# Kernel tuning notes

Measured on AMD Instinct MI355X. Metric: run time of the kernel, lower is better.

## Reference

```python
import jax
import jax.numpy as jnp
from jax import lax

D_MODEL = 2048
BATCH = 4
SEQ = 4096
DEPTH = 2

GRID_W = 64
CTX_LEN = 256
HEAD_DIM = 128
EPS = 1e-6
N_MOD = 9
N_BRANCH = 3
FFN_DIM = 256 * ((8 * D_MODEL // 3 + 255) // 256)
A_GROUPS = D_MODEL // (4 * HEAD_DIM)
A_CHUNK = 128
A_WIDTH = A_GROUPS * HEAD_DIM
B_HEADS = D_MODEL // (4 * HEAD_DIM)
B_DK = HEAD_DIM // 2
B_DV = HEAD_DIM
B_KW = B_HEADS * B_DK
B_VW = B_HEADS * B_DV
B_RANK = 16
B_TAU = 16.0
B_CHUNK = 64
C_HEADS = D_MODEL // (2 * HEAD_DIM)
C_KV_HEADS = C_HEADS // 4
C_QW = C_HEADS * HEAD_DIM
C_KVW = C_KV_HEADS * HEAD_DIM
C_WINDOW = 128
C_BLOCK = 128
ROPE_BASE = 10000.0
COL_BK = 0
COL_BV = COL_BK + B_KW
COL_CK = COL_BV + B_VW
COL_CV = COL_CK + C_KVW
CTX_STATE_COLS = COL_CV + C_KVW
COL_AU = CTX_STATE_COLS
COL_AV = COL_AU + A_WIDTH
COL_BQ = COL_AV + A_WIDTH
COL_BG = COL_BQ + B_KW
COL_CQ = COL_BG + B_VW
COL_GATE = COL_CQ + C_QW
IN_COLS = COL_GATE + N_BRANCH * D_MODEL


def rms_norm(x, gain):
    xf = x.astype(jnp.float32)
    y = xf * lax.rsqrt(jnp.mean(xf * xf, axis=-1, keepdims=True) + EPS)
    return (y * gain.astype(jnp.float32)).astype(x.dtype)


def layer_norm(x, gain):
    xf = x.astype(jnp.float32)
    mu = jnp.mean(xf, axis=-1, keepdims=True)
    var = jnp.mean(jnp.square(xf - mu), axis=-1, keepdims=True)
    return ((xf - mu) * lax.rsqrt(var + EPS) * gain.astype(jnp.float32)).astype(x.dtype)


def modulate(h, shift, scale):
    return h * (1 + scale) + shift


def swiglu(h, w_up, w_down):
    gate, val = jnp.split(h @ w_up, 2, axis=-1)
    return (jax.nn.silu(gate) * val) @ w_down


def cols(z, start, width):
    return z[..., start:start + width]


def heads(z, start, width, n, d):
    return cols(z, start, width).reshape(z.shape[0], z.shape[1], n, d)


def flip(t):
    return jnp.flip(t, axis=1)


def rope_axis(x, pos):
    half = x.shape[-1] // 2
    inv_freq = ROPE_BASE ** (-jnp.arange(half, dtype=jnp.float32) / half)
    ang = pos.astype(jnp.float32)[:, None] * inv_freq[None, :]
    cos = jnp.cos(ang)[:, None, :]
    sin = jnp.sin(ang)[:, None, :]
    xf = x.astype(jnp.float32)
    x1, x2 = xf[..., :half], xf[..., half:]
    return jnp.concatenate([x1 * cos - x2 * sin, x1 * sin + x2 * cos], axis=-1).astype(x.dtype)


def rope_2d(x):
    L = x.shape[1]
    rows = L // GRID_W
    row = jnp.repeat(jnp.arange(rows), GRID_W)
    col = jnp.tile(jnp.arange(GRID_W), rows)
    ax = x.shape[-1] // 2
    return jnp.concatenate([rope_axis(x[..., :ax], row), rope_axis(x[..., ax:], col)], axis=-1)


def chunk_spatial_gating(u, v, v_gain, w_s, b_s):
    B_, L, _ = u.shape
    u = jax.nn.gelu(u)
    v = layer_norm(jax.nn.gelu(v), v_gain)
    vr = v.reshape(B_, L // A_CHUNK, A_CHUNK, A_GROUPS, HEAD_DIM)
    mixed = jnp.einsum('gpq,bnqgd->bnpgd', w_s, vr) + b_s.T[None, None, :, :, None]
    return u * mixed.reshape(B_, L, A_WIDTH)


def gla_log_decay(h, w1, w2, bias):
    logit = ((h @ w1) @ w2 + bias).astype(jnp.float32)
    return (jax.nn.log_sigmoid(logit) / B_TAU).reshape(h.shape[0], h.shape[1], B_HEADS, B_DK)


def gla_chunked(q, k, v, g, s0):
    B_, L, H, _ = q.shape
    n = L // B_CHUNK

    def to_chunks(t):
        return t.reshape(B_, n, B_CHUNK, H, t.shape[-1]).transpose(1, 0, 3, 2, 4)

    qc, kc, vc, gc = to_chunks(q), to_chunks(k), to_chunks(v), to_chunks(g)
    bc = jnp.cumsum(gc, axis=3)
    b_last = bc[:, :, :, -1:, :]
    q_in = qc * jnp.exp(bc)
    k_in = kc * jnp.exp(-bc)
    k_out = kc * jnp.exp(b_last - bc)
    mask = jnp.tril(jnp.ones((B_CHUNK, B_CHUNK), dtype=bool))
    attn = jnp.where(mask, jnp.einsum('nbhtd,nbhsd->nbhts', q_in, k_in), 0.0)
    intra = jnp.einsum('nbhts,nbhsv->nbhtv', attn, vc)

    def step(s, inp):
        qi, ko, vi, bl = inp
        o = jnp.einsum('bhtd,bhdv->bhtv', qi, s)
        s = s * jnp.exp(bl[:, :, 0, :])[..., None] + jnp.einsum('bhsd,bhsv->bhdv', ko, vi)
        return s, o

    s_fin, inter = lax.scan(step, s0, (q_in, k_out, vc, b_last))
    o = (intra + inter).transpose(1, 0, 3, 2, 4).reshape(B_, L, H, v.shape[-1])
    return o, s_fin


def gla_final_state(k, v, g):
    b = jnp.cumsum(g, axis=1)
    w = jnp.exp(b[:, -1:] - b)
    return jnp.einsum('blhd,blhv->bhdv', k * w, v)


def gla_output(o, og, gain):
    o = rms_norm(o, gain).reshape(o.shape[0], o.shape[1], B_VW).astype(og.dtype)
    return o * jax.nn.silu(og)


def window_attention(q, k, v, k_ctx, v_ctx, sink):
    B_, L, H, D = q.shape
    KV = k.shape[2]
    G = H // KV
    nb = L // C_BLOCK
    scale = D ** -0.5
    qb = q.reshape(B_, nb, C_BLOCK, KV, G, D)
    pad = ((0, 0), (C_BLOCK, C_BLOCK), (0, 0), (0, 0))

    def band(t):
        tp = jnp.pad(t, pad).reshape(B_, nb + 2, C_BLOCK, KV, D)
        return jnp.concatenate([tp[:, :-2], tp[:, 1:-1], tp[:, 2:]], axis=2)

    kb, vb = band(k), band(v)
    s_loc = jnp.einsum('bnqkgd,bnjkd->bkgnqj', qb, kb).astype(jnp.float32) * scale
    qpos = jnp.arange(nb)[:, None] * C_BLOCK + jnp.arange(C_BLOCK)[None, :]
    kpos = jnp.arange(nb)[:, None] * C_BLOCK - C_BLOCK + jnp.arange(3 * C_BLOCK)[None, :]
    valid = ((jnp.abs(qpos[:, :, None] - kpos[:, None, :]) <= C_WINDOW)
             & (kpos[:, None, :] >= 0) & (kpos[:, None, :] < L))
    s_loc = jnp.where(valid, s_loc, -jnp.inf)
    s_ctx = jnp.einsum('bnqkgd,bjkd->bkgnqj', qb, k_ctx).astype(jnp.float32) * scale
    s_sink = jnp.broadcast_to(sink.astype(jnp.float32).reshape(KV, G)[None, :, :, None, None, None],
                              s_loc.shape[:-1] + (1,))
    p = jax.nn.softmax(jnp.concatenate([s_loc, s_ctx, s_sink], axis=-1), axis=-1)
    n_loc = 3 * C_BLOCK
    n_ctx = k_ctx.shape[1]
    o = (jnp.einsum('bkgnqj,bnjkd->bnqkgd', p[..., :n_loc].astype(v.dtype), vb)
         + jnp.einsum('bkgnqj,bjkd->bnqkgd', p[..., n_loc:n_loc + n_ctx].astype(v.dtype), v_ctx))
    return o.reshape(B_, L, H * D)


def context_attention(q, k, v, sink):
    B_, L, H, D = q.shape
    KV = k.shape[2]
    G = H // KV
    qg = q.reshape(B_, L, KV, G, D)
    s = jnp.einsum('bqkgd,bjkd->bkgqj', qg, k).astype(jnp.float32) * D ** -0.5
    s_sink = jnp.broadcast_to(sink.astype(jnp.float32).reshape(KV, G)[None, :, :, None, None],
                              s.shape[:-1] + (1,))
    p = jax.nn.softmax(jnp.concatenate([s, s_sink], axis=-1), axis=-1)[..., :-1]
    o = jnp.einsum('bkgqj,bjkd->bqkgd', p.astype(v.dtype), v)
    return o.reshape(B_, L, H * D)


def branch_merge(z, a, b, c, w_br_a, w_br_b, w_br_c, w_out):
    g_a, g_b, g_c = jnp.split(jax.nn.sigmoid(cols(z, COL_GATE, N_BRANCH * D_MODEL)), N_BRANCH, axis=-1)
    merged = g_a * (a @ w_br_a) + g_b * (b @ w_br_b) + g_c * (c @ w_br_c)
    return merged @ w_out


def token_mix(h, hc, need_ctx, w_in, a_v_gain, a_ws, a_bs, b_dw1, b_dw2, b_db, b_norm_g,
              c_q_gain, c_k_gain, c_sink, w_br_a, w_br_b, w_br_c, w_out):
    B_ = h.shape[0]
    z = h @ w_in
    zc = hc @ (w_in if need_ctx else w_in[:, :CTX_STATE_COLS])

    a_out = chunk_spatial_gating(cols(z, COL_AU, A_WIDTH), cols(z, COL_AV, A_WIDTH), a_v_gain, a_ws, a_bs)

    def gla_kvg(zz, hh):
        k = heads(zz, COL_BK, B_KW, B_HEADS, B_DK).astype(jnp.float32)
        v = heads(zz, COL_BV, B_VW, B_HEADS, B_DV).astype(jnp.float32)
        g_f = gla_log_decay(hh, b_dw1[0], b_dw2[0], b_db[0])
        g_b = gla_log_decay(hh, b_dw1[1], b_dw2[1], b_db[1])
        return k, v, g_f, g_b

    k, v, g_f, g_b = gla_kvg(z, h)
    q = heads(z, COL_BQ, B_KW, B_HEADS, B_DK).astype(jnp.float32) * B_DK ** -0.5
    kc, vc, gc_f, gc_b = gla_kvg(zc, hc)
    if need_ctx:
        qc = heads(zc, COL_BQ, B_KW, B_HEADS, B_DK).astype(jnp.float32) * B_DK ** -0.5
        zero = jnp.zeros((B_, B_HEADS, B_DK, B_DV), jnp.float32)
        oc_f, s_f = gla_chunked(qc, kc, vc, gc_f, zero)
        oc_b, s_b = gla_chunked(flip(qc), flip(kc), flip(vc), flip(gc_b), zero)
    else:
        s_f = gla_final_state(kc, vc, gc_f)
        s_b = gla_final_state(flip(kc), flip(vc), flip(gc_b))
    o_f, _ = gla_chunked(q, k, v, g_f, s_f)
    o_b, _ = gla_chunked(flip(q), flip(k), flip(v), flip(g_b), s_b)
    b_out = gla_output(o_f + flip(o_b), cols(z, COL_BG, B_VW), b_norm_g)

    def kv_heads(zz):
        kk = rms_norm(heads(zz, COL_CK, C_KVW, C_KV_HEADS, HEAD_DIM), c_k_gain)
        vv = heads(zz, COL_CV, C_KVW, C_KV_HEADS, HEAD_DIM)
        return kk, vv

    k_att, v_att = kv_heads(z)
    kc_att, vc_att = kv_heads(zc)
    q_att = rope_2d(rms_norm(heads(z, COL_CQ, C_QW, C_HEADS, HEAD_DIM), c_q_gain))
    c_out = window_attention(q_att, rope_2d(k_att), v_att, kc_att, vc_att, c_sink)

    out = branch_merge(z, a_out, b_out, c_out, w_br_a, w_br_b, w_br_c, w_out)
    if not need_ctx:
        return out, None
    ac_out = chunk_spatial_gating(cols(zc, COL_AU, A_WIDTH), cols(zc, COL_AV, A_WIDTH), a_v_gain, a_ws, a_bs)
    bc_out = gla_output(oc_f + flip(oc_b), cols(zc, COL_BG, B_VW), b_norm_g)
    qc_att = rms_norm(heads(zc, COL_CQ, C_QW, C_HEADS, HEAD_DIM), c_q_gain)
    cc_out = context_attention(qc_att, kc_att, vc_att, c_sink)
    out_c = branch_merge(zc, ac_out, bc_out, cc_out, w_br_a, w_br_b, w_br_c, w_out)
    return out, out_c


def setup_inputs(seed: int = 0) -> dict:
    key = jax.random.key(seed)
    ks = jax.random.split(key, 24)
    D = D_MODEL

    def nrm(k, shape, scale):
        return jax.random.normal(k, shape, jnp.float32) * scale

    return {
        'x': nrm(ks[0], (BATCH, SEQ, D), 1.0),
        'c': nrm(ks[1], (BATCH, D), 1.0),
# ... rest of the reference not shown
```

## Files before the change

kernel.hip:

```cpp
#include <hip/hip_runtime.h>
#include <cstdio>
#include <cstdint>

#ifndef N_LAUNCH_MODE
#define N_LAUNCH_MODE 1
#endif

#ifndef PROBE_SKIPEPI
#define PROBE_SKIPEPI 0
#endif
namespace pg8 {
#define PG8_LAS __attribute__((address_space(3)))
typedef unsigned short bf16_t;
typedef short bf16x8 __attribute__((ext_vector_type(8)));
typedef float f32x4 __attribute__((ext_vector_type(4)));
typedef unsigned u32x4 __attribute__((ext_vector_type(4)));
typedef unsigned u32x2 __attribute__((ext_vector_type(2)));
constexpr int BM = 256, BK = 64, HALF = 128, HTB = HALF * BK * 2, STAGE_BYTES = 8 * HTB, NXCD = 8, WGM = 8;

__host__ __device__ __forceinline__ int lds_byte(int r, int c) { const int st = (r >> 4) * 2 + (c >> 5), rr = r & 15, cc = c & 31, ob = rr * 64 + cc * 2; return st * 1024 + (ob ^ (((ob >> 9) & 1) << 5)); }
__host__ __device__ __forceinline__ void stage_rc(int b, int& R, int& C) { const int st = b / 1024, sb = b % 1024, swz = sb ^ (((sb >> 9) & 1) << 5); R = (st >> 1) * 16 + swz / 64; C = (st & 1) * 32 + (swz % 64) / 2; }
__host__ __device__ __forceinline__ int perm32(int rho) { const int n = rho >> 4, i = rho & 15; return 8 * (i >> 2) + 4 * n + (i & 3); }

struct Unit { int pm, pn, ks, nt; unsigned koff; };
// ... 361 lines not shown
    unsigned sum, cnt, mine, sp = 0u;
    for (;;) {
        sum = 0u; cnt = 0u; mine = 0u;
#pragma unroll
        for (unsigned j = 0; j < 16; ++j) { const unsigned c = xb_ld(&bar[XB_XCNT(j)]); sum += c; cnt += (c > 0u) ? 1u : 0u; mine = (j == x) ? c : mine; }
        if (sum == G) break;
        __builtin_amdgcn_s_sleep(1);
        if ((++sp & 255u) == 0u) { if (xb_ld(&bar[XB_TMO])) break; if (sp > XB_SPIN_CAP) { atomicAdd(&bar[XB_TMO], 1u); break; } }
    }
    nloc = mine > 0u ? mine : 1u; nx = cnt > 0u ? cnt : 1u;
}
__device__ __forceinline__ void xcd_barrier(const XcdBarrier& b) {
    asm volatile("s_waitcnt vmcnt(0)" ::: "memory");
    __syncthreads();
    if (threadIdx.x == 0) {
        unsigned* bar = b.bar;
        __builtin_amdgcn_s_waitcnt(0);
        unsigned nloc = b.st[0], nx = b.st[1];
        if (nloc == 0u) { xcd_barrier_complete(bar, b.x, nloc, nx); b.st[0] = nloc; b.st[1] = nx; }
        const unsigned old = xb_add(&bar[XB_XSUB(b.x)], 1u);
        const unsigned gen = old / nloc;
        if (old + 1u == (gen + 1u) * nloc) {
            __builtin_amdgcn_fence(__ATOMIC_RELEASE, "agent");
            asm volatile("s_waitcnt vmcnt(0)" ::: "memory");
            const unsigned og = xb_add(&bar[XB_TOP], 1u);
            const unsigned tg = og / nx;
            if (og + 1u == (tg + 1u) * nx) xb_add(&bar[XB_TOPGEN], 1u);
            else XB_SPIN(xb_ld(&bar[XB_TOPGEN]) == tg, bar);
            __builtin_amdgcn_fence(__ATOMIC_ACQUIRE, "agent");
            xb_add(&bar[XB_XGEN(b.x)], 1u);
            asm volatile("s_waitcnt vmcnt(0)" ::: "memory");
        } else {
            XB_SPIN(xb_ld(&bar[XB_XGEN(b.x)]) == gen, bar);
            __builtin_amdgcn_fence(__ATOMIC_ACQUIRE, "agent");
            asm volatile("s_waitcnt vmcnt(0)" ::: "memory");
        }
    }
    __syncthreads();
}

struct Frame {
    LAS unsigned char* lds;
    int tid, lane, wave, G, gw, ngw;
    unsigned char* ws;
};
struct Args { const float* in[24]; float* out; unsigned char* ws; int ph_lo, ph_hi; };
#define WSP(T, off) ((T*)(F.ws + (off)))
__device__ __forceinline__ bf16* wptr(const Frame& F, int l, size_t off) { return (bf16*)(F.ws + WS_W) + (size_t)l * W_LAYER_E + off; }
__device__ __forceinline__ const float* modp(const Frame& F, int l, int bidx, int k) { return (const float*)(F.ws + WS_MOD) + ((size_t)(l * 5 + bidx) * NMOD + k) * D; }

__device__ __forceinline__ int opqv(int v) { asm volatile("" : "+v"(v)); return v; }
__device__ __forceinline__ int opqs(int v) { asm volatile("" : "+s"(v)); return v; }
#define PH_IDS const int tid = opqv(F.tid), lane = tid & 63, wave = opqs(F.wave), gw = blockIdx.x * NWAVES + wave, ngw = F.G * NWAVES; (void)tid; (void)lane; (void)wave; (void)gw; (void)ngw
__device__ __forceinline__ void transpose_item(const float* W, int N, int ldk, bf16* WT, int k0, int nsrc0, int ndst0, LAS float* scr, int lane) {
    float tv[32];
#pragma unroll
    for (int i = 0; i < 32; ++i) { const int kk = 2 * i + (lane >> 5); tv[i] = W[(size_t)(k0 + kk) * N + nsrc0 + (lane & 31)]; }
#pragma unroll
    for (int i = 0; i < 32; ++i) { const int kk = 2 * i + (lane >> 5); scr[kk * 33 + (lane & 31)] = tv[i]; }
    LDS_WAIT(); asm volatile("" ::: "memory");
    const int c = lane & 7;
#pragma unroll
    for (int j = 0; j < 4; ++j) { const int n = (lane >> 3) + 8 * j; const LAS float* s = scr + (8 * c) * 33 + n;
        v4u o; o.x = pk2(s[0 * 33], s[1 * 33]); o.y = pk2(s[2 * 33], s[3 * 33]); o.z = pk2(s[4 * 33], s[5 * 33]); o.w = pk2(s[6 * 33], s[7 * 33]);
        *(v4u*)(WT + (size_t)(ndst0 + n) * ldk + k0 + 8 * c) = o; }
    LDS_WAIT(); asm volatile("" ::: "memory");
}
constexpr int I_UP = 32 * 352, I_DN = 88 * 64, I_IN = 32 * 320, I_BA = 8 * 64, I_BC = 16 * 64, I_OUT = 32 * 64;
constexpr int I_LAYER = 2 * I_UP + 2 * I_DN + I_IN + 2 * I_BA + I_BC + I_OUT;
__device__ __forceinline__ void conv_item(const Args& args, Frame& F, int l, int r, LAS float* scr, int lane) {
    const float* src; bf16* dst; int N, K; bool up = false; int ldk = 0;
    if (r < 2 * I_UP) { const int f = r / I_UP; r %= I_UP; src = args.in[7] + (size_t)(l * 2 + f) * D * 2 * FFN; dst = wptr(F, l, WO_UP + f * W_UP_E); N = 2 * FFN; K = D; up = true; }
    else if ((r -= 2 * I_UP) < 2 * I_DN) { const int f = r / I_DN; r %= I_DN; src = args.in[8] + (size_t)(l * 2 + f) * FFN * D; dst = wptr(F, l, WO_DN + f * W_DN_E); N = D; K = FFN; }
    else if ((r -= 2 * I_DN) < I_IN) { src = args.in[9] + (size_t)l * D * INC; dst = wptr(F, l, WO_IN); N = INC; K = D; }
    else if ((r -= I_IN) < I_BA) { src = args.in[20] + (size_t)l * 512 * D; dst = wptr(F, l, WO_BRA); N = D; K = 512; ldk = D; }
    else if ((r -= I_BA) < I_BA) { src = args.in[21] + (size_t)l * 512 * D; dst = wptr(F, l, WO_BRA) + 512; N = D; K = 512; ldk = D; }
    else if ((r -= I_BA) < I_BC) { src = args.in[22] + (size_t)l * 1024 * D; dst = wptr(F, l, WO_BRA) + 1024; N = D; K = 1024; ldk = D; }
    else { r -= I_BC; src = args.in[23] + (size_t)l * D * D; dst = wptr(F, l, WO_OUT); N = D; K = D; }
    const int nblk = N / 32, kb = r / nblk, nb = r % nblk, ndst0 = 32 * nb;
    int nsrc0 = ndst0;
    if (up) { const int pn = ndst0 >> 8, w = ndst0 & 255; nsrc0 = (w >> 7) * FFN + 128 * pn + (w & 127); }
    transpose_item(src, N, ldk ? ldk : K, dst, 64 * kb, nsrc0, ndst0, scr, lane);
}
__device__ __forceinline__ void conv_slot(const Args& args, Frame& F, int i0, int cnt, int j, int nj) {
    PH_IDS;
    if (j < 0 || j >= nj) return;
    LAS float* scr = (LAS float*)(F.lds + wave * 16384);
    for (int it = i0 + j * NWAVES + wave; it < i0 + cnt; it += nj * NWAVES) conv_item(args, F, 1, it, scr, lane);
    __syncthreads();
}
constexpr int CS_UP1 = 6400, CS_DN1 = 7680, CS_IN = 7680, CS_MRG = 19712, CS_UP2 = 6400, CS_ALL = CS_UP1 + CS_DN1 + CS_IN + CS_MRG + CS_UP2;
static_assert(CS_ALL <= I_LAYER, "conversion slots");
__device__ __forceinline__ void phase_prologue(const Args& args, Frame& F) {
    PH_IDS;
    LAS float* scr = (LAS float*)(F.lds + wave * 16384);
    for (int it = gw; it < I_LAYER + (I_LAYER - CS_ALL); it += ngw) { if (it < I_LAYER) conv_item(args, F, 0, it, scr, lane); else conv_item(args, F, 1, CS_ALL + (it - I_LAYER), scr, lane); }
    for (int l = 0; l < 2; ++l) {
        bf16* dst = wptr(F, l, WO_LR); const float* w1 = args.in[13] + (size_t)l * 2 * D * 16;
        for (int i = blockIdx.x * 512 + tid; i < 32 * D; i += F.G * 512) { const int n = i / D, k = i % D;
            dst[i] = (bf16)f2bf(w1[((size_t)(n >> 4) * D + k) * 16 + (n & 15)]); }
    }
    __syncthreads();
    LAS float* cact = (LAS float*)F.lds;
    LAS float* red = (LAS float*)(F.lds + 40960);
    for (int i = tid; i < 5 * D; i += 512) { const int b = i / D, k = i % D; const float v = b < 4 ? args.in[1][b * D + k] : args.in[3][k]; cact[i] = silu_f(v); }
    __syncthreads();
    for (int u = blockIdx.x; u < 256; u += F.G) {
        const int l = u >> 7, cb = (u & 127) * 144;
        if (tid < 504) {
            const int cg = tid % 36, ks = tid / 36, k0 = ks * 147, k1 = (k0 + 147) < D ? (k0 + 147) : D;
            f32x4 a0 = {0, 0, 0, 0}, a1 = a0, a2 = a0, a3 = a0, a4 = a0;
            const float* wp = args.in[4] + (size_t)l * D * (NMOD * D) + cb + cg * 4;
#pragma unroll 4
            for (int k = k0; k < k1; ++k) { const f32x4 w = *(const f32x4*)(wp + (size_t)k * (NMOD * D));
                a0 += cact[k] * w; a1 += cact[D + k] * w; a2 += cact[2 * D + k] * w; a3 += cact[3 * D + k] * w; a4 += cact[4 * D + k] * w; }
            LAS float* rp = red + ks * 720 + cg * 4;
#pragma unroll
            for (int j = 0; j < 4; ++j) { rp[j] = a0[j]; rp[144 + j] = a1[j]; rp[288 + j] = a2[j]; rp[432 + j] = a3[j]; rp[576 + j] = a4[j]; }
        }
        __syncthreads();
        for (int idx = tid; idx < 720; idx += 512) { const int i = idx / 144, cc = idx % 144; float s = 0.f;
#pragma unroll
            for (int ks = 0; ks < 14; ++ks) s += red[ks * 720 + idx];
            s += args.in[5][(size_t)l * NMOD * D + cb + cc];
            ((float*)(F.ws + WS_MOD))[(size_t)(l * 5 + i) * NMOD * D + cb + cc] = s; }
        __syncthreads();
    }
}

template <int NS> __device__ __forceinline__ void phase_norm(const Args& args, Frame& F, int l, int which, bool first, int nrows, const float* pgate, float pscale) {
    PH_IDS;
    float* xbuf = WSP(float, WS_XBUF); bf16* HA = WSP(bf16, WS_HA);
    const float* gain = args.in[6] + (size_t)(l * 3 + which) * D;
    for (int row = gw; row < nrows; row += ngw) {
        const float* src = first ? (row < ML ? args.in[0] + (size_t)row * D : args.in[2] + (size_t)(row - ML) * D) : xbuf + (size_t)row * D;
        const int bidx = row < ML ? (row >> 12) : 4;
        const float* sh = modp(F, l, bidx, 3 * which), * sc = modp(F, l, bidx, 3 * which + 1);
        f32x4 v[8]; float ss = 0.f;
#pragma unroll
        for (int j = 0; j < 8; ++j) v[j] = ((const f32x4*)src)[lane + 64 * j];
        const bool upd = (pgate != nullptr) && row >= ML;
        if (upd) { const float* pp = WSP(float, WS_PART) + (size_t)(row - ML) * D;
#pragma unroll
            for (int j = 0; j < 8; ++j) { f32x4 pa[NS];
#pragma unroll
                for (int ks = 0; ks < NS; ++ks) pa[ks] = ((const f32x4*)(pp + (size_t)ks * MC * D))[lane + 64 * j];
                f32x4 a = pa[0];
#pragma unroll
                for (int ks = 1; ks < NS; ++ks) a += pa[ks];
                v[j] += pscale * ((const f32x4*)pgate)[lane + 64 * j] * a; } }
#pragma unroll
        for (int j = 0; j < 8; ++j) ss += (v[j].x * v[j].x + v[j].y * v[j].y) + (v[j].z * v[j].z + v[j].w * v[j].w);
        const float rstd = rsqrtf(wave_sum(ss) * (1.f / D) + EPS);
        if ((first && row >= ML) || upd) {
#pragma unroll
            for (int j = 0; j < 8; ++j) ((f32x4*)(xbuf + (size_t)row * D))[lane + 64 * j] = v[j];
        }
#pragma unroll
        for (int j = 0; j < 8; ++j) { const int c4 = lane + 64 * j;
            const f32x4 g = ((const f32x4*)gain)[c4], s1 = ((const f32x4*)sc)[c4], s0 = ((const f32x4*)sh)[c4];
            const f32x4 h = v[j] * rstd * g * (1.f + s1) + s0;
            v2u o; o.x = pk2(h.x, h.y); o.y = pk2(h.z, h.w);
            ((v2u*)(HA + (size_t)row * D))[c4] = o; }
    }
}

__device__ __forceinline__ void lr_block(const Args& args, Frame& F, int l, int rb) {
    PH_IDS;
    const bf16* HA = WSP(bf16, WS_HA); const bf16* W = wptr(F, l, WO_LR); float* LR = WSP(float, WS_LR);
    const int fr = lane & 15, fq = lane >> 4, k0 = 256 * wave;
    f32x4 acc[4][2];
#pragma unroll
    for (int mt = 0; mt < 4; ++mt) { acc[mt][0] = (f32x4){0.f, 0.f, 0.f, 0.f}; acc[mt][1] = acc[mt][0]; }
#pragma unroll 2
    for (int ks = 0; ks < 8; ++ks) { const int k = k0 + 32 * ks + 8 * fq;
        const bf16x8 b0 = *(const bf16x8*)(W + (size_t)fr * D + k), b1 = *(const bf16x8*)(W + (size_t)(16 + fr) * D + k);
#pragma unroll
        for (int mt = 0; mt < 4; ++mt) { const bf16x8 a = *(const bf16x8*)(HA + (size_t)(64 * rb + 16 * mt + fr) * D + k);
            acc[mt][0] = MFMA16(b0, a, acc[mt][0]); acc[mt][1] = MFMA16(b1, a, acc[mt][1]); } }
    LAS float* part = (LAS float*)F.lds;
#pragma unroll
    for (int mt = 0; mt < 4; ++mt)
#pragma unroll
        for (int nt = 0; nt < 2; ++nt) *(LAS f32x4*)(part + wave * 2048 + (16 * mt + fr) * 32 + 16 * nt + 4 * fq) = acc[mt][nt];
    __syncthreads();
    { f32x4 a = *(const LAS f32x4*)(part + tid * 4);
#pragma unroll
      for (int w = 1; w < 8; ++w) a += *(const LAS f32x4*)(part + w * 2048 + tid * 4);
      *(f32x4*)(LR + (size_t)64 * rb * 32 + tid * 4) = a; }
    __syncthreads();
}

__device__ __forceinline__ void phase_prep(const Args& args, Frame& F, int l) {
    PH_IDS;
    const bf16* Z = WSP(bf16, WS_Z); bf16* QN = WSP(bf16, WS_QN); bf16* KN = WSP(bf16, WS_KN); bf16* VN = WSP(bf16, WS_VN);
    const float* qg = args.in[17] + l * 128, * kg = args.in[18] + l * 128, * avg = args.in[10] + l * 512;
// ... 322 lines not shown
                    for (int kt = 0; kt < 4; ++kt)
#pragma unroll
                        for (int j = 0; j < 4; ++j) { const int dlt = qpos - (64 * jt + 16 * kt + 4 * fq + j); if (dlt > 128 || dlt < -128) s[kt][qt][j] = -__builtin_inff(); } } } }
        bf16x8 pf[2][2];
#pragma unroll
        for (int qt = 0; qt < 2; ++qt) {
            float mx = s[0][qt][0];
#pragma unroll
            for (int kt = 0; kt < 4; ++kt)
#pragma unroll
                for (int j = 0; j < 4; ++j) mx = fmaxf(mx, s[kt][qt][j]);
            mx = fmaxf(mx, __shfl_xor(mx, 16)); mx = fmaxf(mx, __shfl_xor(mx, 32));
            if (__any(mx - mrun[qt] > 8.f)) {
                const float mn = fmaxf(mrun[qt], mx), alpha = __builtin_amdgcn_exp2f(mrun[qt] - mn); mrun[qt] = mn; lsum[qt] *= alpha;
#pragma unroll
                for (int nt = 0; nt < 8; ++nt) o[nt][qt] *= alpha; }
            const float mref = mrun[qt]; float rs = 0.f;
#pragma unroll
            for (int kt = 0; kt < 4; ++kt)
#pragma unroll
                for (int j = 0; j < 4; ++j) { const float p = __builtin_amdgcn_exp2f(s[kt][qt][j] - mref); s[kt][qt][j] = p; rs += p; }
            rs += __shfl_xor(rs, 16); rs += __shfl_xor(rs, 32);
            lsum[qt] += rs;
#pragma unroll
            for (int kp = 0; kp < 2; ++kp) { const v2u lo = pack4(s[2 * kp][qt]), hi = pack4(s[2 * kp + 1][qt]); const v4u w = {lo.x, lo.y, hi.x, hi.y}; pf[qt][kp] = __builtin_bit_cast(bf16x8, w); }
        }
#pragma unroll
        for (int kp = 0; kp < 2; ++kp)
#pragma unroll
            for (int nt = 0; nt < 8; ++nt) { const bf16x8 x = tr_frag(Vb, 272, 2 * kp, 2 * kp + 1, 16 * nt, fr, fq);
                o[nt][0] = MFMA16(x, pf[0][kp], o[nt][0]); o[nt][1] = MFMA16(x, pf[1][kp], o[nt][1]); }
        if (i + 1 < ntl) AT_STORE((i + 1) & 1);
        __syncthreads();
    }
#undef AT_LOAD
#undef AT_STORE
#pragma unroll
    for (int qt = 0; qt < 2; ++qt) { const float inv = 1.f / lsum[qt]; bf16* orow = ABC + (size_t)(qrow0 + qoff + 16 * qt + fr) * D + 1024 + h * 128 + 4 * fq;
#pragma unroll
        for (int nt = 0; nt < 8; ++nt) *(v2u*)(orow + 16 * nt) = pack4(o[nt][qt] * inv); }
}

constexpr int NPL = 13, NPH = 1 + 2 * NPL;
__global__ void __launch_bounds__(NWAVES * 64, 2) fwd_kernel(Args args) {
    extern __shared__ __attribute__((aligned(16))) unsigned char lds[];
    Frame F;
    F.lds = (LAS unsigned char*)lds;
    F.tid = threadIdx.x; F.lane = F.tid & 63; F.wave = __builtin_amdgcn_readfirstlane(F.tid >> 6);
    F.G = gridDim.x; F.gw = blockIdx.x * NWAVES + F.wave; F.ngw = F.G * NWAVES;
    F.ws = args.ws;
    volatile LAS unsigned* MISC = (volatile LAS unsigned*)(F.lds + MISC_OFF);
    for (int u = F.tid; u < (LDS_BYTES - LDSCTL_OFF) / 4; u += NWAVES * 64) ((LAS unsigned*)(F.lds + LDSCTL_OFF))[u] = 0u;
    __syncthreads();
    const int lo = args.ph_lo, hi = args.ph_hi;
    XcdBarrier bar; bar.bar = (unsigned*)(F.ws + WS_CTL) + CW_BAR; bar.x = 0; bar.st = nullptr;
    if (hi - lo > 1) bar = xcd_barrier_post((unsigned*)(F.ws + WS_CTL) + CW_BAR, MISC + 8);
#ifndef PHMASK
#define PHMASK 0xFFFF
#endif
#define EN(j) ((PHMASK >> (j)) & 1)
#ifndef PROBE_DUP
#define PROBE_DUP 0x0
#endif
#define REPS(j) (1 + ((PROBE_DUP >> (j)) & 1))
#define IN(k) (lo <= (k) && (k) < hi)
#define SEAM(k) do { if (IN(k) && IN((k) + 1)) xcd_barrier(bar); } while (0)
    PG8_LAS unsigned char* ring = (PG8_LAS unsigned char*)(F.lds + RING_OFF);
    const int bx = blockIdx.x;

    if (EN(15) && IN(0)) for (int rep = 0; rep < REPS(15); ++rep) { phase_prologue(args, F); } SEAM(0);

    for (int l = 0; l < 2; ++l) {
        const int P = 1 + l * NPL;
        const bool lastl = (l == 1);
        bf16* HA = WSP(bf16, WS_HA); bf16* ACT = WSP(bf16, WS_Z); bf16* Zb = WSP(bf16, WS_Z); bf16* ABC = WSP(bf16, WS_ABC);
        float* xbuf = WSP(float, WS_XBUF);
        const float* PNONE = nullptr;
        bf16* HAc = HA + (size_t)ML * D; bf16* ACTc = ACT + (size_t)ML * FFN; bf16* ABCc = ABC + (size_t)ML * D;
        float* PART = WSP(float, WS_PART);
        if (EN(0) && IN(P + 0)) for (int rep = 0; rep < REPS(0); ++rep) { phase_norm<4>(args, F, l, 0, l == 0, MT, (l == 1 && rep == 0) ? modp(F, 0, 4, 8) : PNONE, 0.5f); } SEAM(P + 0);
        if (EN(1) && IN(P + 1)) for (int rep = 0; rep < REPS(1); ++rep) {
            { pg8::Gemm g{HA, wptr(F, l, WO_UP), D, D}; pg8::TwoPartOrder S; S.init(2 * FFN / 256, D, 2 * FFN / 256, 1, D, F.G, bx);
              pg8::EpiUp E{ACT, FFN, 0}; pg8::gemm_phase<pg8::EpiUp, pg8::TwoPartOrder>(ring, g, S, E); }
            if (l == 0 && rep == 0) conv_slot(args, F, 0, CS_UP1, bx - 176, 80);
            } SEAM(P + 1);
        if (EN(2) && IN(P + 2)) for (int rep = 0; rep < REPS(2); ++rep) {
            { pg8::Gemm g{ACT, wptr(F, l, WO_DN), FFN, FFN}; pg8::TwoPartOrder S; S.init(D / 256, FFN, D / 256, 4, FFN / 4, F.G, bx);
              pg8::EpiResidPart E{{l == 0 ? args.in[0] : xbuf, xbuf, modp(F, l, 0, 2), NMOD * D, rep + 1 == REPS(2) ? 0.5f : 0.f}, {PART}}; pg8::gemm_phase<pg8::EpiResidPart, pg8::TwoPartOrder>(ring, g, S, E); }
            if (l == 0 && rep == 0) conv_slot(args, F, CS_UP1, CS_DN1, bx - 128, 128);
            } SEAM(P + 2);
        if (EN(3) && IN(P + 3)) for (int rep = 0; rep < REPS(3); ++rep) { phase_norm<4>(args, F, l, 1, false, MT, rep == 0 ? modp(F, l, 4, 2) : PNONE, 0.5f); } SEAM(P + 3);
        if (EN(4) && IN(P + 4)) for (int rep = 0; rep < REPS(4); ++rep) {
            { pg8::Gemm g{HA, wptr(F, l, WO_IN), D, D}; pg8::TwoPartOrder S; S.init(INC / 256, D, (lastl ? 1280 : INC) / 256, 1, D, F.G, bx);
              pg8::EpiBf16 E{Zb, INC, 0, rep + 1 < REPS(4), COL_GATE / 256}; pg8::gemm_phase<pg8::EpiBf16, pg8::TwoPartOrder>(ring, g, S, E); }
            for (int rb = (bx + 192) % F.G; rb < MT / 64; rb += F.G) lr_block(args, F, l, rb);
            if (l == 0 && rep == 0) conv_slot(args, F, CS_UP1 + CS_DN1, CS_IN, bx - 160, 96);
        } SEAM(P + 4);
        if (EN(5) && IN(P + 5)) for (int rep = 0; rep < REPS(5); ++rep) { phase_prep(args, F, l); __syncthreads(); for (int u = bx; u < 4 * 4 * 68; u += F.G) gla1_unit(args, F, l, u); } SEAM(P + 5);
        if (EN(6) && IN(P + 6)) for (int rep = 0; rep < REPS(6); ++rep) { if (rep == 0) gla_scan(args, F);
            for (int u = bx; u < 512; u += F.G) attn_unit(args, F, l, u);
            __syncthreads();
            for (int u = (bx + 96) % F.G; u < 4 * ((lastl ? ML : MT) / 128); u += F.G) gmlp_unit(args, F, l, u); } SEAM(P + 6);
        if (EN(7) && IN(P + 7)) for (int rep = 0; rep < REPS(7); ++rep) { if (l == 0) { for (int u = 512 + bx; u < 544; u += F.G) attn_unit(args, F, l, u); __syncthreads(); }
            for (int u = (bx + 224) % F.G; u < 4 * 4 * (lastl ? 64 : 68); u += F.G) gla3_unit(args, F, l, lastl ? (u & 3) + 4 * ((u >> 2) % 64 + 68 * (u >> 8)) : u); } SEAM(P + 7);
        const int nMm = (lastl ? ML : MT) / 256;
        if (EN(8) && IN(P + 8)) for (int rep = 0; rep < REPS(8); ++rep) { pg8::Gemm g{ABC, wptr(F, l, WO_BRA), D, D}; pg8::MergeOrder S; S.init(nMm, D / 256, F.G, bx);
            pg8::EpiMergeR E{Zb + COL_GATE, INC, HA}; pg8::gemm_phase<pg8::EpiMergeR, pg8::MergeOrder>(ring, g, S, E);
            if (l == 0 && rep == 0) conv_slot(args, F, CS_UP1 + CS_DN1 + CS_IN, CS_MRG, bx - 32, 224);
            } SEAM(P + 8);
        if (EN(9) && IN(P + 9)) for (int rep = 0; rep < REPS(9); ++rep) {
            { pg8::Gemm g{HA, wptr(F, l, WO_OUT), D, D}; pg8::TwoPartOrder S; S.init(D / 256, D, lastl ? 0 : D / 256, 8, D / 8, F.G, bx);
              pg8::EpiResidPart E{{xbuf, xbuf, modp(F, l, 0, 5), NMOD * D, rep + 1 == REPS(9) ? 1.0f : 0.f}, {PART}}; pg8::gemm_phase<pg8::EpiResidPart, pg8::TwoPartOrder>(ring, g, S, E); } } SEAM(P + 9);
        if (EN(10) && IN(P + 10)) for (int rep = 0; rep < REPS(10); ++rep) { phase_norm<8>(args, F, l, 2, false, lastl ? ML : MT, (!lastl && rep == 0) ? modp(F, l, 4, 5) : PNONE, 1.0f); } SEAM(P + 10);
        if (EN(11) && IN(P + 11)) for (int rep = 0; rep < REPS(11); ++rep) {
            { pg8::Gemm g{HA, wptr(F, l, WO_UP + W_UP_E), D, D}; pg8::TwoPartOrder S; S.init(2 * FFN / 256, D, lastl ? 0 : 2 * FFN / 256, 1, D, F.G, bx);
              pg8::EpiUp E{ACT, FFN, 0}; pg8::gemm_phase<pg8::EpiUp, pg8::TwoPartOrder>(ring, g, S, E); }
            if (l == 0 && rep == 0) conv_slot(args, F, CS_UP1 + CS_DN1 + CS_IN + CS_MRG, CS_UP2, bx - 176, 80);
            } SEAM(P + 11);
        if (EN(12) && IN(P + 12)) for (int rep = 0; rep < REPS(12); ++rep) {
            { pg8::Gemm g{ACT, wptr(F, l, WO_DN + W_DN_E), FFN, FFN}; pg8::TwoPartOrder S; S.init(D / 256, FFN, lastl ? 0 : D / 256, 4, FFN / 4, F.G, bx);
              pg8::EpiResidPart E{{xbuf, (lastl && rep + 1 == REPS(12)) ? args.out : xbuf, modp(F, l, 0, 8), NMOD * D, rep + 1 == REPS(12) ? 0.5f : 0.f}, {PART}}; pg8::gemm_phase<pg8::EpiResidPart, pg8::TwoPartOrder>(ring, g, S, E); } }
        if (!lastl) SEAM(P + 12);
    }
#undef IN
#undef SEAM
}

extern "C" void kernel_launch(void* const* d_in, const int* in_sizes, int n_in, void* d_out, int out_size, void* d_ws, size_t ws_size, hipStream_t stream) {
    static int grid = 0;
    if (grid == 0) {
        if (n_in != 24 || out_size != ML * D || ws_size < WS_END) { fprintf(stderr, "kernel_launch: unexpected shapes (n_in %d out %d ws %zu need %zu)\n", n_in, out_size, ws_size, (size_t)WS_END); grid = -1; return; }
        int dev = 0, cus = 0, per_cu = 0;
        if (hipGetDevice(&dev) != hipSuccess || hipDeviceGetAttribute(&cus, hipDeviceAttributeMultiprocessorCount, dev) != hipSuccess) { grid = -1; return; }
        if (hipFuncSetAttribute((const void*)fwd_kernel, hipFuncAttributeMaxDynamicSharedMemorySize, LDS_BYTES) != hipSuccess) { fprintf(stderr, "kernel_launch: hipFuncSetAttribute failed\n"); grid = -1; return; }
        if (hipOccupancyMaxActiveBlocksPerMultiprocessor(&per_cu, (const void*)fwd_kernel, NWAVES * 64, LDS_BYTES) != hipSuccess || per_cu < 1)
            fprintf(stderr, "kernel_launch: occupancy query reports %d blocks per CU\n", per_cu);
        (void)hipGetLastError();
        grid = cus;
    }
    if (grid < 0) return;
    if (hipMemsetAsync((char*)d_ws + WS_CTL, 0, CTL_ZERO_BYTES, stream) != hipSuccess) return;
    Args a{};
    for (int i = 0; i < 24; ++i) a.in[i] = (const float*)d_in[i];
    a.out = (float*)d_out; a.ws = (unsigned char*)d_ws;
#if N_LAUNCH_MODE == 1
    a.ph_lo = 0; a.ph_hi = NPH;
    hipLaunchKernelGGL(fwd_kernel, dim3(grid), dim3(NWAVES * 64), LDS_BYTES, stream, a);
#else
    for (int p = 0; p < NPH; ++p) { a.ph_lo = p; a.ph_hi = p + 1; hipLaunchKernelGGL(fwd_kernel, dim3(grid), dim3(NWAVES * 64), LDS_BYTES, stream, a); }
#endif
}
```

Baseline: 7.394 ms.

## Defer more weight conversion from prologue into idle-CU slots across both layers

The prologue used to convert all of layer 0's weights plus the layer-1 remainder up front. Now it converts only the first up projection and a small prefix of a unified conversion queue. The rest of the fp32→bf16 weight transposes are spread over idle-block slots in later GEMM phases of both layers, and static asserts check that each weight is ready before it is used. This moves conversion work off the serial prologue so it overlaps with compute, at the cost of extra contention in those phases. The modulation matvec loop unroll is also raised from 4 to 12.

Result: no change. 7.347 ms (-0.6%).

```diff
diff --git a/kernel.hip b/kernel.hip
--- a/kernel.hip
+++ b/kernel.hip
@@ -467,19 +467,42 @@
     if (up) { const int pn = ndst0 >> 8, w = ndst0 & 255; nsrc0 = (w >> 7) * FFN + 128 * pn + (w & 127); }
     transpose_item(src, N, ldk ? ldk : K, dst, 64 * kb, nsrc0, ndst0, scr, lane);
 }
-__device__ __forceinline__ void conv_slot(const Args& args, Frame& F, int i0, int cnt, int j, int nj) {
+constexpr int I_BR = 2 * I_BA + I_BC;
+constexpr int CQ_L0 = I_LAYER - I_UP, CQ_ALL = CQ_L0 + I_LAYER;
+__device__ __forceinline__ void conv_q(const Args& args, Frame& F, int q, LAS float* scr, int lane) {
+    int l = 0;
+    if (q >= CQ_L0) { l = 1; q -= CQ_L0; if (q < I_UP) { conv_item(args, F, 1, q, scr, lane); return; } q -= I_UP; }
+    int r;
+    if (q < I_DN) r = 2 * I_UP + q;
+    else if ((q -= I_DN) < I_IN + I_BR + I_OUT) r = 2 * I_UP + 2 * I_DN + q;
+    else if ((q -= I_IN + I_BR + I_OUT) < I_UP) r = I_UP + q;
+    else r = 2 * I_UP + I_DN + (q - I_UP);
+    conv_item(args, F, l, r, scr, lane);
+}
+__device__ __forceinline__ void conv_slot(const Args& args, Frame& F, int q0, int cnt, int j, int nj) {
     PH_IDS;
     if (j < 0 || j >= nj) return;
+    const int q1 = (q0 + cnt) < CQ_ALL ? (q0 + cnt) : CQ_ALL;
     LAS float* scr = (LAS float*)(F.lds + wave * 16384);
-    for (int it = i0 + j * NWAVES + wave; it < i0 + cnt; it += nj * NWAVES) conv_item(args, F, 1, it, scr, lane);
-    __syncthreads();
-}
-constexpr int CS_UP1 = 6400, CS_DN1 = 7680, CS_IN = 7680, CS_MRG = 19712, CS_UP2 = 6400, CS_ALL = CS_UP1 + CS_DN1 + CS_IN + CS_MRG + CS_UP2;
-static_assert(CS_ALL <= I_LAYER, "conversion slots");
+    for (int q = q0 + j * NWAVES + wave; q < q1; q += nj * NWAVES) conv_q(args, F, q, scr, lane);
+    __syncthreads();
+}
+constexpr int CQ_PRE = 2048;
+constexpr int CQ_N[2][6] = {{6400, 7680, 7680, 19712, 6400, 7680}, {6400, 7680, 20000, 0, 0, 0}};
+constexpr int cq_start(int l, int k) { int s = CQ_PRE; for (int a = 0; a < 2; ++a) for (int b = 0; b < 6; ++b) { if (a == l && b == k) return s; s += CQ_N[a][b]; } return s; }
+static_assert(cq_start(0, 1) >= I_DN, "down[0] of layer 0 ready before its down phase");
+static_assert(cq_start(0, 2) >= I_DN + I_IN, "in of layer 0");
+static_assert(cq_start(0, 3) >= I_DN + I_IN + I_BR, "branch lifts of layer 0");
+static_assert(cq_start(0, 4) >= I_DN + I_IN + I_BR + I_OUT + I_UP, "out and up[1] of layer 0 (both before the up2 slot)");
+static_assert(cq_start(0, 5) >= CQ_L0, "down[1] of layer 0");
+static_assert(cq_start(1, 0) >= CQ_L0 + I_UP, "up[0] of layer 1");
+static_assert(cq_start(1, 1) >= CQ_L0 + I_UP + I_DN, "down[0] of layer 1");
+static_assert(cq_start(1, 2) >= CQ_L0 + I_UP + I_DN + I_IN, "in of layer 1");
+static_assert(cq_start(1, 3) >= CQ_ALL, "everything converted before layer 1's merge");
 __device__ __forceinline__ void phase_prologue(const Args& args, Frame& F) {
     PH_IDS;
     LAS float* scr = (LAS float*)(F.lds + wave * 16384);
-    for (int it = gw; it < I_LAYER + (I_LAYER - CS_ALL); it += ngw) { if (it < I_LAYER) conv_item(args, F, 0, it, scr, lane); else conv_item(args, F, 1, CS_ALL + (it - I_LAYER), scr, lane); }
+    for (int it = gw; it < I_UP + CQ_PRE; it += ngw) { if (it < I_UP) conv_item(args, F, 0, it, scr, lane); else conv_q(args, F, it - I_UP, scr, lane); }
     for (int l = 0; l < 2; ++l) {
         bf16* dst = wptr(F, l, WO_LR); const float* w1 = args.in[13] + (size_t)l * 2 * D * 16;
         for (int i = blockIdx.x * 512 + tid; i < 32 * D; i += F.G * 512) { const int n = i / D, k = i % D;
@@ -496,7 +519,7 @@
             const int cg = tid % 36, ks = tid / 36, k0 = ks * 147, k1 = (k0 + 147) < D ? (k0 + 147) : D;
             f32x4 a0 = {0, 0, 0, 0}, a1 = a0, a2 = a0, a3 = a0, a4 = a0;
             const float* wp = args.in[4] + (size_t)l * D * (NMOD * D) + cb + cg * 4;
-#pragma unroll 4
+#pragma unroll 12
             for (int k = k0; k < k1; ++k) { const f32x4 w = *(const f32x4*)(wp + (size_t)k * (NMOD * D));
                 a0 += cact[k] * w; a1 += cact[D + k] * w; a2 += cact[2 * D + k] * w; a3 += cact[3 * D + k] * w; a4 += cact[4 * D + k] * w; }
             LAS float* rp = red + ks * 720 + cg * 4;
@@ -985,19 +1008,19 @@
         if (EN(1) && IN(P + 1)) for (int rep = 0; rep < REPS(1); ++rep) {
             { pg8::Gemm g{HA, wptr(F, l, WO_UP), D, D}; pg8::TwoPartOrder S; S.init(2 * FFN / 256, D, 2 * FFN / 256, 1, D, F.G, bx);
               pg8::EpiUp E{ACT, FFN, 0}; pg8::gemm_phase<pg8::EpiUp, pg8::TwoPartOrder>(ring, g, S, E); }
-            if (l == 0 && rep == 0) conv_slot(args, F, 0, CS_UP1, bx - 176, 80);
+            if (rep == 0) conv_slot(args, F, cq_start(l, 0), l == 0 ? CQ_N[0][0] : CQ_N[1][0], bx - 176, 80);
             } SEAM(P + 1);
         if (EN(2) && IN(P + 2)) for (int rep = 0; rep < REPS(2); ++rep) {
             { pg8::Gemm g{ACT, wptr(F, l, WO_DN), FFN, FFN}; pg8::TwoPartOrder S; S.init(D / 256, FFN, D / 256, 4, FFN / 4, F.G, bx);
               pg8::EpiResidPart E{{l == 0 ? args.in[0] : xbuf, xbuf, modp(F, l, 0, 2), NMOD * D, rep + 1 == REPS(2) ? 0.5f : 0.f}, {PART}}; pg8::gemm_phase<pg8::EpiResidPart, pg8::TwoPartOrder>(ring, g, S, E); }
-            if (l == 0 && rep == 0) conv_slot(args, F, CS_UP1, CS_DN1, bx - 128, 128);
+            if (rep == 0) conv_slot(args, F, cq_start(l, 1), l == 0 ? CQ_N[0][1] : CQ_N[1][1], bx - 128, 128);
             } SEAM(P + 2);
         if (EN(3) && IN(P + 3)) for (int rep = 0; rep < REPS(3); ++rep) { phase_norm<4>(args, F, l, 1, false, MT, rep == 0 ? modp(F, l, 4, 2) : PNONE, 0.5f); } SEAM(P + 3);
         if (EN(4) && IN(P + 4)) for (int rep = 0; rep < REPS(4); ++rep) {
             { pg8::Gemm g{HA, wptr(F, l, WO_IN), D, D}; pg8::TwoPartOrder S; S.init(INC / 256, D, (lastl ? 1280 : INC) / 256, 1, D, F.G, bx);
               pg8::EpiBf16 E{Zb, INC, 0, rep + 1 < REPS(4), COL_GATE / 256}; pg8::gemm_phase<pg8::EpiBf16, pg8::TwoPartOrder>(ring, g, S, E); }
             for (int rb = (bx + 192) % F.G; rb < MT / 64; rb += F.G) lr_block(args, F, l, rb);
-            if (l == 0 && rep == 0) conv_slot(args, F, CS_UP1 + CS_DN1, CS_IN, bx - 160, 96);
+            if (rep == 0) { if (l == 0) conv_slot(args, F, cq_start(0, 2), CQ_N[0][2], bx - 160, 96); else conv_slot(args, F, cq_start(1, 2), CQ_N[1][2], bx - 20, 236); }
         } SEAM(P + 4);
         if (EN(5) && IN(P + 5)) for (int rep = 0; rep < REPS(5); ++rep) { phase_prep(args, F, l); __syncthreads(); for (int u = bx; u < 4 * 4 * 68; u += F.G) gla1_unit(args, F, l, u); } SEAM(P + 5);
         if (EN(6) && IN(P + 6)) for (int rep = 0; rep < REPS(6); ++rep) { if (rep == 0) gla_scan(args, F);
@@ -1009,7 +1032,7 @@
         const int nMm = (lastl ? ML : MT) / 256;
         if (EN(8) && IN(P + 8)) for (int rep = 0; rep < REPS(8); ++rep) { pg8::Gemm g{ABC, wptr(F, l, WO_BRA), D, D}; pg8::MergeOrder S; S.init(nMm, D / 256, F.G, bx);
             pg8::EpiMergeR E{Zb + COL_GATE, INC, HA}; pg8::gemm_phase<pg8::EpiMergeR, pg8::MergeOrder>(ring, g, S, E);
-            if (l == 0 && rep == 0) conv_slot(args, F, CS_UP1 + CS_DN1 + CS_IN, CS_MRG, bx - 32, 224);
+            if (l == 0 && rep == 0) conv_slot(args, F, cq_start(0, 3), CQ_N[0][3], bx - 32, 224);
             } SEAM(P + 8);
         if (EN(9) && IN(P + 9)) for (int rep = 0; rep < REPS(9); ++rep) {
             { pg8::Gemm g{HA, wptr(F, l, WO_OUT), D, D}; pg8::TwoPartOrder S; S.init(D / 256, D, lastl ? 0 : D / 256, 8, D / 8, F.G, bx);
@@ -1018,11 +1041,13 @@
         if (EN(11) && IN(P + 11)) for (int rep = 0; rep < REPS(11); ++rep) {
             { pg8::Gemm g{HA, wptr(F, l, WO_UP + W_UP_E), D, D}; pg8::TwoPartOrder S; S.init(2 * FFN / 256, D, lastl ? 0 : 2 * FFN / 256, 1, D, F.G, bx);
               pg8::EpiUp E{ACT, FFN, 0}; pg8::gemm_phase<pg8::EpiUp, pg8::TwoPartOrder>(ring, g, S, E); }
-            if (l == 0 && rep == 0) conv_slot(args, F, CS_UP1 + CS_DN1 + CS_IN + CS_MRG, CS_UP2, bx - 176, 80);
+            if (l == 0 && rep == 0) conv_slot(args, F, cq_start(0, 4), CQ_N[0][4], bx - 176, 80);
             } SEAM(P + 11);
         if (EN(12) && IN(P + 12)) for (int rep = 0; rep < REPS(12); ++rep) {
             { pg8::Gemm g{ACT, wptr(F, l, WO_DN + W_DN_E), FFN, FFN}; pg8::TwoPartOrder S; S.init(D / 256, FFN, lastl ? 0 : D / 256, 4, FFN / 4, F.G, bx);
-              pg8::EpiResidPart E{{xbuf, (lastl && rep + 1 == REPS(12)) ? args.out : xbuf, modp(F, l, 0, 8), NMOD * D, rep + 1 == REPS(12) ? 0.5f : 0.f}, {PART}}; pg8::gemm_phase<pg8::EpiResidPart, pg8::TwoPartOrder>(ring, g, S, E); } }
+              pg8::EpiResidPart E{{xbuf, (lastl && rep + 1 == REPS(12)) ? args.out : xbuf, modp(F, l, 0, 8), NMOD * D, rep + 1 == REPS(12) ? 0.5f : 0.f}, {PART}}; pg8::gemm_phase<pg8::EpiResidPart, pg8::TwoPartOrder>(ring, g, S, E); }
+            if (l == 0 && rep == 0) conv_slot(args, F, cq_start(0, 5), CQ_N[0][5], bx - 128, 128);
+            }
         if (!lastl) SEAM(P + 12);
     }
 #undef IN
```
